# Performance work log

Measured on AMD Instinct MI355X. Metric: run time of the kernel, lower is better.

Reference implementation:

```python
import math
import jax, jax.numpy as jnp
from jax import lax

D_MODEL = 2048
BATCH = 4
SEQ = 4096
DEPTH = 2

GRID_W = 64
CTX_LEN = 256
ATTN_WIDTH = D_MODEL // 2
DA_HEAD_DIM = 128
DA_HEADS = ATTN_WIDTH // (2 * DA_HEAD_DIM)
SSM_WIDTH = D_MODEL // 4
SSM_GROUP = 16
SSM_GROUPS = SSM_WIDTH // SSM_GROUP
SSM_STATE = 64
FOURIER_WIDTH = D_MODEL - ATTN_WIDTH - SSM_WIDTH
FOURIER_HEADS = 4
FOURIER_GROUP = FOURIER_WIDTH // FOURIER_HEADS
MIX_WIDTH = ATTN_WIDTH + SSM_WIDTH + FOURIER_WIDTH
IN_WIDTH = 3 * ATTN_WIDTH + SSM_WIDTH + FOURIER_WIDTH
D_FF = -(-8 * D_MODEL // (3 * 256)) * 256
N_MOD = 6
Q_BLOCK = 128
ROPE_BASE = 10000.0
ROPE_PAIRS = DA_HEAD_DIM // 4
NORM_EPS = 1e-6
SUBLN_EPS = 1e-5
DT_MIN = 1e-3
DT_MAX = 1e-1
C_SCALE = 0.5


def rmsnorm(x, g, eps=NORM_EPS):
    xf = x.astype(jnp.float32)
    y = xf * lax.rsqrt(jnp.mean(xf * xf, axis=-1, keepdims=True) + eps)
    return (y * g.astype(jnp.float32)).astype(x.dtype)


def rope_tables(n_tokens):
    rows = n_tokens // GRID_W
    r = jnp.broadcast_to(jnp.arange(rows, dtype=jnp.float32)[:, None], (rows, GRID_W)).reshape(-1)
    col = jnp.broadcast_to(jnp.arange(GRID_W, dtype=jnp.float32)[None, :], (rows, GRID_W)).reshape(-1)
    inv = ROPE_BASE ** (-jnp.arange(ROPE_PAIRS, dtype=jnp.float32) / ROPE_PAIRS)
    ang = jnp.stack([r[:, None] * inv, col[:, None] * inv], axis=1)
    return jnp.cos(ang), jnp.sin(ang)


def apply_rope2d(x, cos, sin):
    b, t, h, m, d = x.shape
    xf = x.astype(jnp.float32).reshape(b, t, h, m, 2, 2, ROPE_PAIRS)
    x1, x2 = xf[..., 0, :], xf[..., 1, :]
    cs = cos[None, :, None, None]
    sn = sin[None, :, None, None]
    out = jnp.stack([x1 * cs - x2 * sn, x2 * cs + x1 * sn], axis=-2)
    return out.reshape(b, t, h, m, d).astype(x.dtype)


def diff_attend(q, k, v, lam):
    s = jnp.einsum('bqhcd,bkhcd->bhcqk', q, k).astype(jnp.float32) * (DA_HEAD_DIM ** -0.5)
    p = jax.nn.softmax(s, axis=-1)
    a = p[:, :, 0] - lam * p[:, :, 1]
    return jnp.einsum('bhqk,bkhe->bqhe', a.astype(v.dtype), v)


def diff_attention(q, k, v, qc, kc, vc, lam_q1, lam_k1, lam_q2, lam_k2, g_subln, lam_init, cos, sin, need_ctx):
    f32 = jnp.float32
    b, t = q.shape[:2]
    lam = (jnp.exp(jnp.sum(lam_q1.astype(f32) * lam_k1.astype(f32)))
           - jnp.exp(jnp.sum(lam_q2.astype(f32) * lam_k2.astype(f32))) + lam_init)
    q = apply_rope2d(q, cos, sin)
    k = apply_rope2d(k, cos, sin)
    k_all = jnp.concatenate([kc, k], axis=1)
    v_all = jnp.concatenate([vc, v], axis=1)
    nq = t // Q_BLOCK
    qb = q.reshape(b, nq, Q_BLOCK, DA_HEADS, 2, DA_HEAD_DIM).swapaxes(0, 1)
    o = lax.map(lambda blk: diff_attend(blk, k_all, v_all, lam), qb)
    o = o.swapaxes(0, 1).reshape(b, t, DA_HEADS, 2 * DA_HEAD_DIM)

    def finish(o_):
        return (rmsnorm(o_, g_subln, SUBLN_EPS) * (1.0 - lam_init)).reshape(o_.shape[0], o_.shape[1], ATTN_WIDTH)

    out = finish(o)
    out_c = finish(diff_attend(qc, kc, vc, lam)) if need_ctx else None
    return out, out_c


def _scan_combine(left, right):
    a1, b1 = left
    a2, b2 = right
    return a1 * a2, a2 * b1 + b2


def linear_recurrence(a_bar, bu, reverse):
    a_full = jnp.broadcast_to(a_bar, bu.shape)
    return lax.associative_scan(_scan_combine, (a_full, bu), reverse=reverse, axis=1)[1]


def s5_bidirectional(u, uc, a_re, a_im, log_dt, b_re, b_im, c_re, c_im, d_skip, w_glu, b_glu, need_ctx):
    f32 = jnp.float32
    bsz, t = u.shape[:2]
    ug = u.astype(f32).reshape(bsz, t, SSM_GROUPS, SSM_GROUP)
    ucg = uc.astype(f32).reshape(bsz, uc.shape[1], SSM_GROUPS, SSM_GROUP)
    dsk = d_skip.astype(f32).reshape(SSM_GROUPS, SSM_GROUP)
    y = dsk * ug
    yc = dsk * ucg if need_ctx else None
    u_cplx = ug.astype(jnp.complex64)
    uc_cplx = ucg.astype(jnp.complex64)
    for direction in range(2):
        rev = direction == 1
        lam_a = lax.complex(a_re[direction].astype(f32), a_im[direction].astype(f32))
        dt = jnp.exp(log_dt[direction].astype(f32))[:, None]
        a_bar = jnp.exp(lam_a * dt)
        b_bar = ((a_bar - 1.0) / lam_a)[:, :, None] * lax.complex(b_re[direction].astype(f32), b_im[direction].astype(f32))
        c_mat = lax.complex(c_re[direction].astype(f32), c_im[direction].astype(f32))
        h_ctx = linear_recurrence(a_bar, jnp.einsum('btgh,gph->btgp', uc_cplx, b_bar), rev)
        h0 = h_ctx[:, 0] if rev else h_ctx[:, -1]
        bu = jnp.einsum('btgh,gph->btgp', u_cplx, b_bar)
        edge = -1 if rev else 0
        bu = bu.at[:, edge].add(a_bar * h0)
        h = linear_recurrence(a_bar, bu, rev)
        y = y + jnp.real(jnp.einsum('btgp,ghp->btgh', h, c_mat))
        if need_ctx:
            yc = yc + jnp.real(jnp.einsum('btgp,ghp->btgh', h_ctx, c_mat))

    def glu(yy):
        g = jax.nn.gelu(yy.reshape(yy.shape[0], yy.shape[1], SSM_WIDTH))
        return g * jax.nn.sigmoid(g @ w_glu.astype(f32) + b_glu.astype(f32))

    out = glu(y).astype(u.dtype)
    out_c = glu(yc).astype(uc.dtype) if need_ctx else None
    return out, out_c


def fourier_mix(u, w_four, b_four):
    bsz, t = u.shape[:2]
    ug = u.astype(jnp.float32).reshape(bsz, t, FOURIER_HEADS, FOURIER_GROUP)
    mixed = jnp.real(jnp.fft.fft2(ug, axes=(1, 3), norm='ortho')).astype(u.dtype)
    out = jnp.einsum('btgc,gcd->btgd', mixed, w_four) + b_four
    return out.reshape(bsz, t, FOURIER_WIDTH)


def split_in(z):
    b, t = z.shape[:2]
    q = z[..., :ATTN_WIDTH].reshape(b, t, DA_HEADS, 2, DA_HEAD_DIM)
    k = z[..., ATTN_WIDTH:2 * ATTN_WIDTH].reshape(b, t, DA_HEADS, 2, DA_HEAD_DIM)
    v = z[..., 2 * ATTN_WIDTH:3 * ATTN_WIDTH].reshape(b, t, DA_HEADS, 2 * DA_HEAD_DIM)
    u_ssm = z[..., 3 * ATTN_WIDTH:3 * ATTN_WIDTH + SSM_WIDTH]
    u_four = z[..., 3 * ATTN_WIDTH + SSM_WIDTH:]
    return q, k, v, u_ssm, u_four


def swiglu(h, w_gate, w_up, w_down):
    return (jax.nn.silu(h @ w_gate) * (h @ w_up)) @ w_down


def setup_inputs(seed: int = 0) -> dict:
    key = jax.random.key(seed)
    ks = jax.random.split(key, 32)
    f32 = jnp.float32
    L, D, G, P, H = DEPTH, D_MODEL, SSM_GROUPS, SSM_STATE, SSM_GROUP

    def nrm(k, shape, scale):
        return jax.random.normal(k, shape, f32) * scale

    n_idx = jnp.arange(P, dtype=f32)
    return {
        'x': nrm(ks[0], (BATCH, SEQ, D), 1.0),
        'c': nrm(ks[1], (BATCH, D), 1.0),
        'ctx': nrm(ks[2], (BATCH, CTX_LEN, D), 1.0),
        'c_ctx': nrm(ks[3], (D,), 1.0),
        'w_mod': nrm(ks[4], (L, D, N_MOD * D), D ** -0.5),
        'b_mod': nrm(ks[5], (L, N_MOD * D), 0.01),
        'g_mix_pre': 1.0 + nrm(ks[6], (L, D), 0.02),
        'g_mix_post': 1.0 + nrm(ks[7], (L, D), 0.02),
        'g_ffn_pre': 1.0 + nrm(ks[8], (L, D), 0.02),
        'g_ffn_post': 1.0 + nrm(ks[9], (L, D), 0.02),
        'w_in': nrm(ks[10], (L, D, IN_WIDTH), D ** -0.5),
        'w_out': nrm(ks[11], (L, MIX_WIDTH, D), MIX_WIDTH ** -0.5),
        'lam_q1': nrm(ks[12], (L, DA_HEAD_DIM), 0.1),
        'lam_k1': nrm(ks[13], (L, DA_HEAD_DIM), 0.1),
        'lam_q2': nrm(ks[14], (L, DA_HEAD_DIM), 0.1),
        'lam_k2': nrm(ks[15], (L, DA_HEAD_DIM), 0.1),
        'g_subln': 1.0 + nrm(ks[16], (L, 2 * DA_HEAD_DIM), 0.02),
        'ssm_a_re': -0.5 + nrm(ks[17], (L, 2, G, P), 0.01),
        'ssm_a_im': math.pi * n_idx + nrm(ks[18], (L, 2, G, P), 0.01),
        'ssm_log_dt': jax.random.uniform(ks[19], (L, 2, G), f32, minval=math.log(DT_MIN), maxval=math.log(DT_MAX)),
        'ssm_b_re': nrm(ks[20], (L, 2, G, P, H), (2 * H) ** -0.5),
        'ssm_b_im': nrm(ks[21], (L, 2, G, P, H), (2 * H) ** -0.5),
        'ssm_c_re': nrm(ks[22], (L, 2, G, H, P), C_SCALE),
        'ssm_c_im': nrm(ks[23], (L, 2, G, H, P), C_SCALE),
        'ssm_d': nrm(ks[24], (L, SSM_WIDTH), 1.0),
        'w_glu': nrm(ks[25], (L, SSM_WIDTH, SSM_WIDTH), SSM_WIDTH ** -0.5),
        'b_glu': nrm(ks[26], (L, SSM_WIDTH), 0.01),
        'w_four': nrm(ks[27], (L, FOURIER_HEADS, FOURIER_GROUP, FOURIER_GROUP), FOURIER_GROUP ** -0.5),
        'b_four': nrm(ks[28], (L, FOURIER_HEADS, FOURIER_GROUP), 0.01),
        'w_gate': nrm(ks[29], (L, D, D_FF), D ** -0.5),
        'w_up': nrm(ks[30], (L, D, D_FF), D ** -0.5),
        'w_down': nrm(ks[31], (L, D_FF, D), D_FF ** -0.5),
    }


def reference(x, c, ctx, c_ctx, w_mod, b_mod, g_mix_pre, g_mix_post, g_ffn_pre, g_ffn_post, w_in, w_out,
              lam_q1, lam_k1, lam_q2, lam_k2, g_subln, ssm_a_re, ssm_a_im, ssm_log_dt, ssm_b_re, ssm_b_im,
              ssm_c_re, ssm_c_im, ssm_d, w_glu, b_glu, w_four, b_four, w_gate, w_up, w_down):
    n_tok = x.shape[1]
    cos, sin = rope_tables(n_tok)
    xl, xc = x, ctx
    for l in range(DEPTH):
        need_ctx = l < DEPTH - 1
        lam_init = 0.8 - 0.6 * math.exp(-0.3 * l)
        m = (jax.nn.silu(c) @ w_mod[l] + b_mod[l]).reshape(c.shape[0], 1, N_MOD, D_MODEL)
        mc = (jax.nn.silu(c_ctx) @ w_mod[l] + b_mod[l]).reshape(1, 1, N_MOD, D_MODEL)

        h = rmsnorm(xl, g_mix_pre[l]) * (1.0 + m[:, :, 1]) + m[:, :, 0]
        hc = rmsnorm(xc, g_mix_pre[l]) * (1.0 + mc[:, :, 1]) + mc[:, :, 0]
        q, k, v, u_ssm, u_four = split_in(h @ w_in[l])
        qc, kc, vc, uc_ssm, uc_four = split_in(hc @ w_in[l])
        att, att_c = diff_attention(q, k, v, qc, kc, vc, lam_q1[l], lam_k1[l], lam_q2[l], lam_k2[l],
                                    g_subln[l], lam_init, cos, sin, need_ctx)
        ssm, ssm_c = s5_bidirectional(u_ssm, uc_ssm, ssm_a_re[l], ssm_a_im[l], ssm_log_dt[l], ssm_b_re[l],
                                      ssm_b_im[l], ssm_c_re[l], ssm_c_im[l], ssm_d[l], w_glu[l], b_glu[l], need_ctx)
        four = fourier_mix(u_four, w_four[l], b_four[l])
        mix = jnp.concatenate([att, ssm, four], axis=-1) @ w_out[l]
        xl = xl + m[:, :, 2] * rmsnorm(mix, g_mix_post[l])

        f = swiglu(rmsnorm(xl, g_ffn_pre[l]) * (1.0 + m[:, :, 4]) + m[:, :, 3], w_gate[l], w_up[l], w_down[l])
        xl = xl + m[:, :, 5] * rmsnorm(f, g_ffn_post[l])

        if need_ctx:
            four_c = fourier_mix(uc_four, w_four[l], b_four[l])
            mix_c = jnp.concatenate([att_c, ssm_c, four_c], axis=-1) @ w_out[l]
            xc = xc + mc[:, :, 2] * rmsnorm(mix_c, g_mix_post[l])
            fc = swiglu(rmsnorm(xc, g_ffn_pre[l]) * (1.0 + mc[:, :, 4]) + mc[:, :, 3], w_gate[l], w_up[l], w_down[l])
            xc = xc + mc[:, :, 5] * rmsnorm(fc, g_ffn_post[l])
    return xl
```

## Files before the change

### kernel.hip

```cpp
#include <hip/hip_runtime.h>
#include <hip/hip_cooperative_groups.h>
#include <cstdio>
#include <cstdint>
namespace cg = cooperative_groups;

typedef unsigned short bf16_t;
using bf16x8 = __attribute__((ext_vector_type(8))) short;
using s16x4  = __attribute__((ext_vector_type(4))) short;
using f32x4  = __attribute__((ext_vector_type(4))) float;
using f32x16 = __attribute__((ext_vector_type(16))) float;
using u32x4  = __attribute__((ext_vector_type(4))) unsigned;
using u32x2  = __attribute__((ext_vector_type(2))) unsigned;
#define LAS __attribute__((address_space(3)))

constexpr int NB = 4, SEQ = 4096, CTXL = 256, TPB = SEQ + CTXL  , TT = NB * TPB  ;
constexpr int DM = 2048, NIN = 4608, DFF = 5632, NMODC = 6 * DM  ;
constexpr int NTHREADS = 512, SHM_BYTES = 131072;

constexpr size_t al256(size_t x) { return (x + 255) / 256 * 256; }
constexpr size_t OFF_X    = 0;
constexpr size_t OFF_WIN  = OFF_X + (size_t)TT * DM * 4;
constexpr size_t OFF_WOUT = OFF_WIN + (size_t)NIN * DM * 2;
constexpr size_t OFF_WGU  = OFF_WOUT + (size_t)DM * DM * 2;
constexpr size_t OFF_WD   = OFF_WGU + (size_t)2 * DFF * DM * 2;
// ... 125 lines not shown
      E(acc, cur, wr, wc, fr2, fq2); }
    if (!has_next) break;
#pragma unroll
    for (int a = 0; a < 2; ++a)
#pragma unroll
      for (int b = 0; b < 2; ++b)
#pragma unroll
        for (int m = 0; m < 4; ++m)
#pragma unroll
          for (int n = 0; n < 2; ++n) acc[a][b][m][n] = (f32x4){0.f, 0.f, 0.f, 0.f};
    cur = nxt; cA = nA; cB = nB; ++ui;
    if (wr == 1) PG8_BAR;
  }
  PG8_WAIT_V(0);
  PG8_BAR;
#undef PG8_SA
#undef PG8_SB
#undef PG8_STAGE
#undef PG8_LDA
#undef PG8_LDB
#undef PG8_MMA
#undef PG8_WAIT_V
#undef PG8_WAIT_L
#undef PG8_BAR
#undef PG8_SCHED
}
}

namespace at {
constexpr int D = 128, NW = 8, QBLK = 32, KVBLK = 64;
constexpr float SCALE = 0.088388347648318440f;
constexpr float THR = 8.f;
constexpr int LDQ = 1024, LDK = 1024, LDV = 1024, LDO = 2048;
constexpr size_t SHM_V = KVBLK * D * 2, SHM_K = KVBLK * D * 2;
#define KSWZ(row, colB) ((row) * 256 + ((colB) ^ (((row) & 7) << 4)))
#define SBAR() __builtin_amdgcn_sched_barrier(0)
__device__ __forceinline__ int crow(int r, int hi) { return (r & 3) + 8 * (r >> 2) + 4 * hi; }
__device__ __forceinline__ void partialSM(f32x16& p0, f32x16& p1, float& m_reg, float& mn, float& alpha) {
  constexpr float C = SCALE * 1.4426950408889634f;
  float pmax = p0[0];
#pragma unroll
  for (int r = 1; r < 16; ++r) pmax = fmaxf(pmax, p0[r]);
#pragma unroll
  for (int r = 0; r < 16; ++r) pmax = fmaxf(pmax, p1[r]);
  { auto rr = __builtin_amdgcn_permlane32_swap(__float_as_uint(pmax), __float_as_uint(pmax), false, false);
    pmax = fmaxf(__uint_as_float(rr[0]), __uint_as_float(rr[1])); }
  if (__builtin_expect(__all(pmax - m_reg <= THR / SCALE), 1)) { mn = m_reg; alpha = 1.f; }
  else { mn = fmaxf(m_reg, pmax); alpha = __builtin_amdgcn_exp2f((m_reg - mn) * C); m_reg = mn; }
  float mnC = -mn * C;
#pragma unroll
  for (int r = 0; r < 16; ++r) p0[r] = fmaf(p0[r], C, mnC);
#pragma unroll
  for (int r = 0; r < 16; ++r) p1[r] = fmaf(p1[r], C, mnC);
#pragma unroll
  for (int r = 0; r < 16; ++r) p0[r] = __builtin_amdgcn_exp2f(p0[r]);
}
__device__ __forceinline__ void finishSM(f32x16& p0, f32x16& p1, float alpha, float& l_reg, bf16x8& pa0, bf16x8& pa1, bf16x8& pa2, bf16x8& pa3) {
#pragma unroll
  for (int r = 0; r < 16; ++r) p1[r] = __builtin_amdgcn_exp2f(p1[r]);
  float ps = 0;
#pragma unroll
  for (int r = 0; r < 16; ++r) ps += p0[r];
#pragma unroll
  for (int r = 0; r < 16; ++r) ps += p1[r];
  { auto rr = __builtin_amdgcn_permlane32_swap(__float_as_uint(ps), __float_as_uint(ps), false, false);
    ps = __uint_as_float(rr[0]) + __uint_as_float(rr[1]); }
  l_reg = l_reg * alpha + ps;
#define PK4(P, BASE, OUT) do { unsigned a0 = cvtpk(P[BASE + 0], P[BASE + 1]), a1 = cvtpk(P[BASE + 2], P[BASE + 3]);   \
    unsigned b0 = cvtpk(P[BASE + 4], P[BASE + 5]), b1 = cvtpk(P[BASE + 6], P[BASE + 7]);                              \
    auto r0 = __builtin_amdgcn_permlane32_swap(a0, b0, false, false); auto r1 = __builtin_amdgcn_permlane32_swap(a1, b1, false, false); \
    u32x4 w = {r0[0], r1[0], r0[1], r1[1]}; OUT = *reinterpret_cast<bf16x8*>(&w); } while (0)
  PK4(p0, 0, pa0); PK4(p0, 8, pa1); PK4(p1, 0, pa2); PK4(p1, 8, pa3);
#undef PK4
}
__device__ __forceinline__ void qkt(f32x16& p0, f32x16& p1, const char* Ks, const bf16x8* qr, int r32, int hi) {
  p0 = f32x16{}; p1 = f32x16{};
#pragma unroll
  for (int d0 = 0; d0 < 8; ++d0) { int cb = (d0 * 16 + hi * 8) * 2;
    bf16x8 b0 = *reinterpret_cast<const bf16x8*>(Ks + KSWZ(r32, cb));
    bf16x8 b1 = *reinterpret_cast<const bf16x8*>(Ks + KSWZ(32 + r32, cb));
    p0 = __builtin_amdgcn_mfma_f32_32x32x16_bf16(b0, qr[d0], p0, 0, 0, 0);
    p1 = __builtin_amdgcn_mfma_f32_32x32x16_bf16(b1, qr[d0], p1, 0, 0, 0); }
}
__device__ __forceinline__ int v_st(int k, int c) { const int kk = (k & ~0xC) | ((k & 4) << 1) | ((k & 8) >> 1); return ((kk >> 3) * 4 + (c >> 5)) * 512 + ((kk & 7) * 32 + (c & 31)) * 2; }
__device__ __forceinline__ int v_rd_base(int lane) { return ((lane & 3) << 3) | (((lane >> 2) & 3) << 6) | (((lane >> 4) & 1) << 5) | (((lane >> 5) & 1) << 8); }
constexpr int v_rd_off(int d0, int ks, int half) { return d0 * 512 + ks * 4096 + half * 2048; }
template <int OFF> __device__ __forceinline__ s16x4 tr_read(int vb) {
  s16x4 r; asm volatile("ds_read_b64_tr_b16 %0, %1 offset:%2" : "=&v"(r) : "v"(vb), "i"(OFF) : "memory"); return r;
}
template <int D0> __device__ __forceinline__ void pv_one(f32x16& od, int vb, bf16x8 pa0, bf16x8 pa1, bf16x8 pa2, bf16x8 pa3) {
  const s16x4 l0 = tr_read<v_rd_off(D0, 0, 0)>(vb), h0 = tr_read<v_rd_off(D0, 0, 1)>(vb), l1 = tr_read<v_rd_off(D0, 1, 0)>(vb), h1 = tr_read<v_rd_off(D0, 1, 1)>(vb);
  const s16x4 l2 = tr_read<v_rd_off(D0, 2, 0)>(vb), h2 = tr_read<v_rd_off(D0, 2, 1)>(vb), l3 = tr_read<v_rd_off(D0, 3, 0)>(vb), h3 = tr_read<v_rd_off(D0, 3, 1)>(vb);
  asm volatile("s_waitcnt lgkmcnt(0)" ::: "memory"); SBAR();
#define PK(L, H) (bf16x8){L[0], L[1], L[2], L[3], H[0], H[1], H[2], H[3]}
  od = __builtin_amdgcn_mfma_f32_32x32x16_bf16(pa0, PK(l0, h0), od, 0, 0, 0);
  od = __builtin_amdgcn_mfma_f32_32x32x16_bf16(pa1, PK(l1, h1), od, 0, 0, 0);
  od = __builtin_amdgcn_mfma_f32_32x32x16_bf16(pa2, PK(l2, h2), od, 0, 0, 0);
  od = __builtin_amdgcn_mfma_f32_32x32x16_bf16(pa3, PK(l3, h3), od, 0, 0, 0);
#undef PK
}
__device__ __forceinline__ void pv_d0(f32x16* o, int vb, bf16x8 pa0, bf16x8 pa1, bf16x8 pa2, bf16x8 pa3) {
  pv_one<0>(o[0], vb, pa0, pa1, pa2, pa3); pv_one<1>(o[1], vb, pa0, pa1, pa2, pa3); pv_one<2>(o[2], vb, pa0, pa1, pa2, pa3); pv_one<3>(o[3], vb, pa0, pa1, pa2, pa3);
}
__device__ __forceinline__ void body(const bf16_t* __restrict__ Qb, const bf16_t* __restrict__ Kh, const bf16_t* __restrict__ Vh, bf16_t* __restrict__ Ob, int seq, char* lds) {
  int tid_ = threadIdx.x; asm volatile("" : "+v"(tid_));
  const int tid = tid_, wid = tid >> 6, lane = tid & 63, r32 = lane & 31, hi = lane >> 5;
  char* V_lds = lds; char* K_lds = lds + 2 * SHM_V;
  float* ws = (float*)(lds + 2 * SHM_V + 2 * SHM_K) + wid * 64; float* li_l = ws; float* al_l = ws + 32;
  float m_reg = -1e30f, l_reg = 0; f32x16 o[4] = {}; bf16x8 qr[8];
  const bf16_t* Qw = Qb + (long)(wid * QBLK + r32) * LDQ + hi * 8;
#pragma unroll
  for (int d0 = 0; d0 < 8; ++d0) qr[d0] = *reinterpret_cast<const bf16x8*>(Qw + d0 * 16);
  const int sr = tid >> 4, sc = (tid & 15) * 8, vst0 = v_st(sr, sc), vst1 = v_st(32 + sr, sc);
  const int vb0 = (int)(uintptr_t)(LAS char*)V_lds + v_rd_base(lane);
  bf16x8 sA_vs0, sA_vs1, sA_ks0, sA_ks1, sB_vs0, sB_vs1, sB_ks0, sB_ks1;
#define SLOAD(S, k0) do { S##_vs0 = *reinterpret_cast<const bf16x8*>(&Vh[(long)((k0) + sr) * LDV + sc]); S##_vs1 = *reinterpret_cast<const bf16x8*>(&Vh[(long)((k0) + 32 + sr) * LDV + sc]); \
    S##_ks0 = *reinterpret_cast<const bf16x8*>(&Kh[(long)((k0) + sr) * LDK + sc]); S##_ks1 = *reinterpret_cast<const bf16x8*>(&Kh[(long)((k0) + 32 + sr) * LDK + sc]); } while (0)
#define SWRITE(b, S) do { *(bf16x8*)(V_lds + (b) * SHM_V + vst0) = S##_vs0; *(bf16x8*)(V_lds + (b) * SHM_V + vst1) = S##_vs1; int kc = sc * 2; \
    *(bf16x8*)(K_lds + (b) * SHM_K + KSWZ(sr, kc)) = S##_ks0; *(bf16x8*)(K_lds + (b) * SHM_K + KSWZ(32 + sr, kc)) = S##_ks1; } while (0)
#define SWAIT() asm volatile("s_waitcnt vmcnt(4)" ::: "memory")
#define RESC(a) do { if (__any((a) < 1.f)) { if (hi == 0) al_l[r32] = (a); asm volatile("s_waitcnt lgkmcnt(0)" ::: "memory"); \
    for (int d = 0; d < 4; ++d) for (int r = 0; r < 16; ++r) o[d][r] *= al_l[crow(r, hi)]; } } while (0)
  f32x16 pA0, pA1, pB0, pB1; float mnA, mnB, alA, alB; bf16x8 pa0, pa1, pa2, pa3; const int NT = seq / KVBLK;
  SLOAD(sA, 0); asm volatile("s_waitcnt vmcnt(0)" ::: "memory"); SWRITE(0, sA); __syncthreads();
  qkt(pA0, pA1, K_lds, qr, r32, hi); partialSM(pA0, pA1, m_reg, mnA, alA);
  SLOAD(sB, KVBLK); if (2 < NT) SLOAD(sA, 2 * KVBLK);
  SWAIT(); SWRITE(1, sB); __syncthreads();
  for (int j = 1; j + 1 < NT; j += 2) {
    SBAR(); qkt(pB0, pB1, K_lds + SHM_K, qr, r32, hi);
    finishSM(pA0, pA1, alA, l_reg, pa0, pa1, pa2, pa3); SBAR();
    SLOAD(sB, (j + 2) * KVBLK); SBAR();
    pv_d0(o, vb0, pa0, pa1, pa2, pa3); partialSM(pB0, pB1, m_reg, mnB, alB);
    __syncthreads(); SWAIT(); SWRITE(0, sA);
    RESC(alB); __syncthreads();
    SBAR(); qkt(pA0, pA1, K_lds, qr, r32, hi);
    finishSM(pB0, pB1, alB, l_reg, pa0, pa1, pa2, pa3); SBAR();
    if (j + 3 < NT) SLOAD(sA, (j + 3) * KVBLK); SBAR();
    pv_d0(o, vb0 + (int)SHM_V, pa0, pa1, pa2, pa3); partialSM(pA0, pA1, m_reg, mnA, alA);
    __syncthreads(); SWAIT(); SWRITE(1, sB);
    RESC(alA); __syncthreads();
  }
  SBAR(); qkt(pB0, pB1, K_lds + SHM_K, qr, r32, hi);
  finishSM(pA0, pA1, alA, l_reg, pa0, pa1, pa2, pa3); SBAR();
  pv_d0(o, vb0, pa0, pa1, pa2, pa3); partialSM(pB0, pB1, m_reg, mnB, alB);
  __syncthreads(); RESC(alB);
  finishSM(pB0, pB1, alB, l_reg, pa0, pa1, pa2, pa3); SBAR();
  pv_d0(o, vb0 + (int)SHM_V, pa0, pa1, pa2, pa3);
  if (hi == 0) li_l[r32] = l_reg; asm volatile("s_waitcnt lgkmcnt(0)" ::: "memory");
  float rli[16];
#pragma unroll
  for (int r = 0; r < 16; ++r) rli[r] = __builtin_amdgcn_rcpf(li_l[crow(r, hi)]);
  bf16_t* Ow = Ob + (long)(wid * QBLK) * LDO;
#pragma unroll
  for (int r = 0; r < 16; ++r) { int orow = crow(r, hi);
#pragma unroll
    for (int d0 = 0; d0 < 4; ++d0) Ow[(long)orow * LDO + d0 * 32 + r32] = (bf16_t)(cvtpk(o[d0][r] * rli[r], 0.f) & 0xffff); }
#undef SLOAD
#undef SWRITE
#undef SWAIT
#undef RESC
  __syncthreads();
}
}

struct Ctx {
  int tid, wid, lane, blk, nblk, gwave, nwave; long gtid, nthr;
};

__device__ __forceinline__ const float* modp(const Params& p, int l, int v, int j) { return (const float*)(p.ws + OFF_MOD) + ((size_t)(l * 5 + v) * NMODC + (size_t)j * DM); }

__device__ __forceinline__ void convert_weights(const Params& p, const Ctx& c, int l, float* lds) {
  constexpr int T0 = 14 * 32, T1 = 8 * 32, T2 = 44 * 32, T3 = 8 * 88, T4 = 2 * 8, TALL = T0 + T1 + T2 + T3 + T4;
  for (int it = c.blk; it < TALL; it += c.nblk) {
    int mat, ti = it;
    if (ti < T0) mat = 0; else if ((ti -= T0) < T1) mat = 1; else if ((ti -= T1) < T2) mat = 2; else if ((ti -= T2) < T3) mat = 3; else { ti -= T3; mat = 4; }
    const float* src; long ld; bf16_t* dst; long dld; int nkt;
    if (mat == 0) { src = p.w_in + (size_t)l * DM * 4096; ld = 4096; dst = (bf16_t*)(p.ws + OFF_WIN); dld = DM; nkt = 32; }
    else if (mat == 1) { src = p.w_out + (size_t)l * DM * DM; ld = DM; dst = (bf16_t*)(p.ws + OFF_WOUT); dld = DM; nkt = 32; }
    else if (mat == 2) { src = p.w_gate + (size_t)l * DM * DFF; ld = DFF; dst = (bf16_t*)(p.ws + OFF_WGU); dld = DM; nkt = 32; }
    else if (mat == 3) { src = p.w_down + (size_t)l * DFF * DM; ld = DM; dst = (bf16_t*)(p.ws + OFF_WD); dld = DFF; nkt = 88; }
    else { src = p.w_glu + (size_t)l * 512 * 512; ld = 512; dst = (bf16_t*)(p.ws + OFF_WGLU); dld = 512; nkt = 8; }
    const int n0 = (ti / nkt) * 256, k0 = (ti % nkt) * 64;
    {
      const int nn = c.tid & 255, kk0 = c.tid >> 8, np = n0 + nn; int scol = np;
      if (mat == 0) { if (np < 2048) scol = (np & ~0x30) | ((np & 16) << 1) | ((np & 32) >> 1); }
      else if (mat == 2) { const int pn = np >> 8, bj = (np >> 7) & 1; scol = pn * 128 + (np & 127); if (bj) src = p.w_up + (size_t)l * DM * DFF; }
      const float* sp = src + (size_t)(k0 + kk0) * ld + scol; float v[32];
#pragma unroll
      for (int i = 0; i < 32; ++i) v[i] = sp[(size_t)(2 * i) * ld];
#pragma unroll
      for (int i = 0; i < 32; ++i) lds[(kk0 + 2 * i) * 257 + nn] = v[i];
    }
    __syncthreads();
    {
      const int kc = (c.tid & 7) * 8;
#pragma unroll
      for (int j = 0; j < 4; ++j) { const int nn = (c.tid >> 3) + 64 * j; float v[8];
#pragma unroll
        for (int i = 0; i < 8; ++i) v[i] = lds[(kc + i) * 257 + nn];
        u32x4 w = {cvtpk(v[0], v[1]), cvtpk(v[2], v[3]), cvtpk(v[4], v[5]), cvtpk(v[6], v[7])};
        *(u32x4*)(dst + (size_t)(n0 + nn) * dld + k0 + kc) = w; }
    }
    __syncthreads();
  }
}

__device__ __forceinline__ void fold_four(const Params& p, const Ctx& c, int l, float* lds) {
  float* WlT = lds;
  float* Wc = lds + 128 * 68;
  const float* wcs = (const float*)(p.ws + OFF_WCS) + (size_t)l * 2 * 4 * 128 * 128;
  bf16_t* dstb = (bf16_t*)(p.ws + OFF_WIN);
  for (int u = c.blk; u < 256; u += c.nblk) {
    const int kt = u & 31, cs = (u >> 5) & 1, g = u >> 6, k0 = kt * 64;
    const float* src = p.w_in + (size_t)l * DM * 4096 + 3584 + g * 128;
    for (int i = c.tid; i < 64 * 128; i += NTHREADS) { const int kk = i >> 7, cc = i & 127; WlT[cc * 68 + kk] = src[(size_t)(k0 + kk) * 4096 + cc]; }
    const float* wsrc = wcs + (size_t)(cs * 4 + g) * 128 * 128;
    for (int i = c.tid; i < 128 * 128; i += NTHREADS) Wc[i] = wsrc[i];
    __syncthreads();
    const int kq = c.tid & 15, dq = c.tid >> 4;
    f32x4 acc[4] = {};
    for (int cc = 0; cc < 128; ++cc) {
      const f32x4 a = *(const f32x4*)(WlT + cc * 68 + kq * 4), w = *(const f32x4*)(Wc + cc * 128 + dq * 4);
#pragma unroll
      for (int di = 0; di < 4; ++di) acc[di] += a * w[di];
    }
#pragma unroll
    for (int di = 0; di < 4; ++di) { u32x2 o = {cvtpk(acc[di][0], acc[di][1]), cvtpk(acc[di][2], acc[di][3])};
      *(u32x2*)(dstb + (size_t)(3584 + cs * 512 + g * 128 + dq * 4 + di) * DM + k0 + kq * 4) = o; }
    __syncthreads();
  }
}


__device__ __forceinline__ void ssm_tables(const Params& p, const Ctx& c) {
  float2* PW = (float2*)(p.ws + OFF_PW); float2* BB = (float2*)(p.ws + OFF_BB);
  for (long i = c.gtid; i < 2L * 32 * 2 * 64; i += c.nthr) { const int pp = (int)(i & 63), idx = (int)(i >> 6);
    const int d = idx & 1, g = (idx >> 1) & 31, l = idx >> 6, iidx = (l * 2 + d) * 32 + g;
    const float lre = p.ssm_a_re[iidx * 64 + pp], lim = p.ssm_a_im[iidx * 64 + pp], dt = expf(p.ssm_log_dt[iidx]);
    float ar = 1.f, ai = 0.f;
    for (int j = 0; j <= 32; ++j) { const float mag = expf(lre * dt * (float)j); float sn, cs; my_sincos(lim * dt * (float)j, sn, cs);
      PW[((size_t)idx * 33 + j) * 64 + pp] = make_float2(mag * cs, mag * sn); if (j == 1) { ar = mag * cs; ai = mag * sn; } }
    const float nr = ar - 1.f, ni = ai, den = 1.f / (lre * lre + lim * lim), cr = (nr * lre + ni * lim) * den, ci = (ni * lre - nr * lim) * den;
    const float* br = p.ssm_b_re + ((size_t)iidx * 64 + pp) * 16; const float* bi = p.ssm_b_im + ((size_t)iidx * 64 + pp) * 16;
// ... 307 lines not shown
#pragma unroll
      for (int m = 0; m < 4; ++m) { const int row = pm * 256 + ai * 128 + wr * 64 + m * 16 + fr;
#pragma unroll
        for (int bj = 0; bj < 2; ++bj)
#pragma unroll
          for (int n = 0; n < 2; ++n) { const int col = pn * 256 + bj * 128 + wc * 32 + n * 16 + fq * 4; const f32x4 z = acc[ai][bj][m][n] + *(const f32x4*)(bg + col);
            const u32x2 gw = *(const u32x2*)(Gg + (size_t)row * 512 + col);
            const float g0 = __uint_as_float(gw[0] << 16), g1 = __uint_as_float(gw[0] & 0xffff0000u), g2 = __uint_as_float(gw[1] << 16), g3 = __uint_as_float(gw[1] & 0xffff0000u);
            u32x2 w = {cvtpk(g0 * sigmoidf_(z[0]), g1 * sigmoidf_(z[1])), cvtpk(g2 * sigmoidf_(z[2]), g3 * sigmoidf_(z[3]))};
            *(u32x2*)(Cat + (size_t)row * DM + 1024 + col) = w; } }
  }
};
__device__ __forceinline__ void phase_glu(const Params& p, const Ctx& c, int l, bool last, LAS unsigned char* lds) {
  SchedMN S; S.A = p.ws + OFF_Z2 + Z2_GG; S.B = p.ws + OFF_WGLU; S.strA = (size_t)256 * 512 * 2; S.strB = (size_t)256 * 512 * 2; S.blk = c.blk; S.nblk = c.nblk;
  S.nM = last ? 64 : 68; S.latonly = last ? 1 : 0; S.nN = 2; S.pn0 = 0; S.nextra = 0;
  EpiGlu E; E.Gg = (const bf16_t*)(p.ws + OFF_Z2 + Z2_GG); E.Cat = (bf16_t*)(p.ws + OFF_Z2 + Z2_CAT); E.bg = p.b_glu + (size_t)l * 512;
  gm::gemm_phase<true>(lds, 512, 512, 512, S, E);
}

struct EpiF32 {
  bf16_t* O;
  __device__ __forceinline__ void operator()(const Acc& acc, const gm::Unit& u, int wr, int wc, int fr, int fq) const {
    bf16_t* dst = O + (size_t)u.pm * 256 * DM + u.pn * 256 + wc * 32 + fq * 4;
#pragma unroll
    for (int ai = 0; ai < 2; ++ai)
#pragma unroll
      for (int m = 0; m < 4; ++m) { bf16_t* dr = dst + (size_t)(ai * 128 + wr * 64 + m * 16 + fr) * DM;
#pragma unroll
        for (int bj = 0; bj < 2; ++bj)
#pragma unroll
          for (int n = 0; n < 2; ++n) { const f32x4 v = acc[ai][bj][m][n]; u32x2 w = {cvtpk(v[0], v[1]), cvtpk(v[2], v[3])}; *(u32x2*)(dr + bj * 128 + n * 16) = w; } }
  }
};
struct SchedSplit { const char *A, *B; size_t strA, strB, kbytes; int nunits, blk, nblk;
  __device__ __forceinline__ bool next(int i, gm::Unit& u) const { const int it = i * nblk + blk; if (it >= nunits) return false; u.pm = it; u.pn = 0; return true; }
  __device__ __forceinline__ const char* pA(const gm::Unit& u) const { const int tile = u.pm & 31, sp = u.pm >> 5; return A + (size_t)((tile >> 3) * 17) * strA + sp * kbytes; }
  __device__ __forceinline__ const char* pB(const gm::Unit& u) const { const int tile = u.pm & 31, sp = u.pm >> 5; return B + (size_t)(tile & 7) * strB + sp * kbytes; } };
struct EpiAcc { bf16_t* SLAB;
  __device__ __forceinline__ void operator()(const Acc& acc, const gm::Unit& u, int wr, int wc, int fr, int fq) const { const int tile = u.pm & 31, sp = u.pm >> 5;
    bf16_t* dst = SLAB + ((size_t)sp * NB * CTXL + (tile >> 3) * 256) * DM + (tile & 7) * 256 + wc * 32 + fq * 4;
#pragma unroll
    for (int ai = 0; ai < 2; ++ai)
#pragma unroll
      for (int m = 0; m < 4; ++m) { bf16_t* dr = dst + (size_t)(ai * 128 + wr * 64 + m * 16 + fr) * DM;
#pragma unroll
        for (int bj = 0; bj < 2; ++bj)
#pragma unroll
          for (int n = 0; n < 2; ++n) { const f32x4 v = acc[ai][bj][m][n]; u32x2 w = {cvtpk(v[0], v[1]), cvtpk(v[2], v[3])}; *(u32x2*)(dr + bj * 128 + n * 16) = w; } }
  } };
template <int KK, int NSPLIT>
__device__ __forceinline__ void phase_gemm_f32out(const Params& p, const Ctx& c, bool last, const char* A, const char* W, char* outp, char* slab, LAS unsigned char* lds) {
  SchedMN S; S.A = A; S.B = W; S.strA = (size_t)256 * KK * 2; S.strB = (size_t)256 * KK * 2; S.blk = c.blk; S.nblk = c.nblk;
  S.nM = 64; S.latonly = 1; S.nN = 8; S.pn0 = 0; S.nextra = 0;
  EpiF32 E; E.O = (bf16_t*)outp;
  gm::gemm_phase<true>(lds, KK, KK, KK, S, E);
  if (!last) { const SchedSplit S2{A, W, (size_t)256 * KK * 2, (size_t)256 * KK * 2, (size_t)(KK / NSPLIT) * 2, 32 * NSPLIT, c.blk, c.nblk}; const EpiAcc E2{(bf16_t*)slab};
    gm::gemm_phase<true>(lds, KK, KK, KK / NSPLIT, S2, E2); }
}

struct EpiGU {
  bf16_t* ACT;
  __device__ __forceinline__ void operator()(const Acc& acc, const gm::Unit& u, int wr, int wc, int fr, int fq) const {
    bf16_t* dst = ACT + (size_t)u.pm * 256 * DFF + u.pn * 128 + wc * 32 + fq * 4;
#pragma unroll
    for (int ai = 0; ai < 2; ++ai)
#pragma unroll
      for (int m = 0; m < 4; ++m) { bf16_t* dr = dst + (size_t)(ai * 128 + wr * 64 + m * 16 + fr) * DFF;
#pragma unroll
        for (int n = 0; n < 2; ++n) { const f32x4 g = acc[ai][0][m][n], uu = acc[ai][1][m][n];
          u32x2 w = {cvtpk(g[0] * sigmoidf_(g[0]) * uu[0], g[1] * sigmoidf_(g[1]) * uu[1]), cvtpk(g[2] * sigmoidf_(g[2]) * uu[2], g[3] * sigmoidf_(g[3]) * uu[3])};
          *(u32x2*)(dr + n * 16) = w; } }
  }
};
__device__ __forceinline__ void phase_gemm_gu(const Params& p, const Ctx& c, bool last, LAS unsigned char* lds) {
  SchedMN S; S.A = p.ws + OFF_HN; S.B = p.ws + OFF_WGU; S.strA = (size_t)256 * DM * 2; S.strB = (size_t)256 * DM * 2; S.blk = c.blk; S.nblk = c.nblk;
  S.nM = last ? 64 : 68; S.latonly = last ? 1 : 0; S.nN = 44; S.pn0 = 0; S.nextra = 0;
  EpiGU E; E.ACT = (bf16_t*)(p.ws + OFF_Z2);
  gm::gemm_phase<true>(lds, DM, DM, DM, S, E);
}

__device__ __forceinline__ void phase_attn(const Params& p, const Ctx& c, int l, char* lds) {
  const bf16_t* Qb = (const bf16_t*)(p.ws + OFF_Z1 + Z1_Q); const bf16_t* Kb = (const bf16_t*)(p.ws + OFF_Z1 + Z1_K); const bf16_t* Vb = (const bf16_t*)(p.ws + OFF_Z1 + Z1_V);
  bf16_t* O = (bf16_t*)(p.ws + OFF_HN);
  const int ntot = (l == 0) ? 1024 + 64 : 1024;
  for (int v = c.blk; v < ntot; v += c.nblk) {
    int combo, qb, seq;
    if (v < 1024) { const int rd = v >> 8, w = v & 255; combo = rd * 16 + (w & 7) * 2 + ((w >> 3) >> 4); qb = 1 + ((w >> 3) & 15); seq = TPB; }
    else { combo = v - 1024; qb = 0; seq = CTXL; }
    const int e = combo & 1, mp = (combo >> 1) & 1, h = (combo >> 2) & 3, b = combo >> 4;
    const size_t r0 = (size_t)b * TPB;
    at::body(Qb + (r0 + qb * 256) * 1024 + (h * 2 + mp) * 128, Kb + r0 * 1024 + (h * 2 + mp) * 128, Vb + r0 * 1024 + h * 256 + e * 128,
             O + (r0 + qb * 256) * DM + (h * 2 + mp) * 256 + e * 128, seq, lds);
  }
}

__device__ __forceinline__ void phase_combine(const Params& p, const Ctx& c, int l, bool last) {
  const bf16_t* O = (const bf16_t*)(p.ws + OFF_HN); bf16_t* Cat = (bf16_t*)(p.ws + OFF_Z2 + Z2_CAT);
  const float* FC = (const float*)(p.ws + OFF_Z2 + Z2_FC); const float* FS = (const float*)(p.ws + OFF_Z2 + Z2_FS);
  const float lam_init = 0.8f - 0.6f * expf(-0.3f * (float)l);
  float lam;
  { const float a1 = p.lam_q1[l * 128 + c.lane] * p.lam_k1[l * 128 + c.lane] + p.lam_q1[l * 128 + 64 + c.lane] * p.lam_k1[l * 128 + 64 + c.lane];
    const float a2 = p.lam_q2[l * 128 + c.lane] * p.lam_k2[l * 128 + c.lane] + p.lam_q2[l * 128 + 64 + c.lane] * p.lam_k2[l * 128 + 64 + c.lane];
    lam = expf(wave_sum(a1)) - expf(wave_sum(a2)) + lam_init; }
  const f32x4 gs = *(const f32x4*)(p.g_subln + (size_t)l * 256 + c.lane * 4);
  for (int row = c.gwave; row < TT; row += c.nwave) { const int t = row % TPB; if (last && t < CTXL) continue;
    const bf16_t* orow = O + (size_t)row * DM; bf16_t* crow_ = Cat + (size_t)row * DM;
#pragma unroll
    for (int h = 0; h < 4; ++h) { const u32x2 a = *(const u32x2*)(orow + (h * 2) * 256 + c.lane * 4), bq = *(const u32x2*)(orow + (h * 2 + 1) * 256 + c.lane * 4);
      f32x4 o; o[0] = __uint_as_float(a[0] << 16) - lam * __uint_as_float(bq[0] << 16); o[1] = __uint_as_float(a[0] & 0xffff0000u) - lam * __uint_as_float(bq[0] & 0xffff0000u);
      o[2] = __uint_as_float(a[1] << 16) - lam * __uint_as_float(bq[1] << 16); o[3] = __uint_as_float(a[1] & 0xffff0000u) - lam * __uint_as_float(bq[1] & 0xffff0000u);
      const float ss = wave_sum(o[0] * o[0] + o[1] * o[1] + o[2] * o[2] + o[3] * o[3]); const float r = rsqrtf(ss * (1.f / 256.f) + 1e-5f) * (1.f - lam_init);
      o = o * r * gs; u32x2 w = {cvtpk(o[0], o[1]), cvtpk(o[2], o[3])}; *(u32x2*)(crow_ + h * 256 + c.lane * 4) = w; }
#pragma unroll
    for (int q = 0; q < 2; ++q) { const int col = q * 256 + c.lane * 4; const size_t o5 = (size_t)row * 512 + col;
      const f32x4 f = *(const f32x4*)(FC + o5) - *(const f32x4*)(FS + o5) + *(const f32x4*)(p.b_four + (size_t)l * 512 + col);
      u32x2 wf = {cvtpk(f[0], f[1]), cvtpk(f[2], f[3])}; *(u32x2*)(crow_ + 1536 + col) = wf; }
  }
}


#define XB_TMO      128
#define XB_XCNT(j)  (256  + 64 * (j))
#define XB_XSUB(j)  (1280 + 64 * (j))
#define XB_XGEN(j)  (2304 + 64 * (j))
#define XB_TOP      3328
#define XB_TOPGEN   3392
#define XCD_BAR_WORDS 3456
#define XB_SPIN_CAP (1u << 18)
__device__ __forceinline__ unsigned xb_ld(unsigned* p)              { return __hip_atomic_load(p, __ATOMIC_RELAXED, __HIP_MEMORY_SCOPE_AGENT); }
__device__ __forceinline__ unsigned xb_add(unsigned* p, unsigned v) { return __hip_atomic_fetch_add(p, v, __ATOMIC_RELAXED, __HIP_MEMORY_SCOPE_AGENT); }
__device__ __forceinline__ unsigned xb_xcc_id() { return (unsigned)__builtin_amdgcn_s_getreg((3 << 11) | 20) & 0xFu; }
#define XB_SPIN(cond, bar) do { unsigned _sp = 0; while (cond) { __builtin_amdgcn_s_sleep(1); \
    if ((++_sp & 255u) == 0u) { if (xb_ld(&(bar)[XB_TMO])) break; if (_sp > XB_SPIN_CAP) { atomicAdd(&(bar)[XB_TMO], 1u); break; } } } } while (0)
struct XcdBarrier { unsigned* bar; unsigned x; volatile LAS unsigned* st; };
__device__ __forceinline__ XcdBarrier xcd_barrier_post(unsigned* bar, volatile LAS unsigned* st) {
  XcdBarrier b; b.bar = bar; b.x = xb_xcc_id(); b.st = st;
  if (threadIdx.x == 0) (void)xb_add(&bar[XB_XCNT(b.x)], 1u);
  return b;
}
__device__ __forceinline__ void xcd_barrier_complete(unsigned* bar, unsigned x, unsigned& nloc, unsigned& nx) {
  const unsigned G = gridDim.x * gridDim.y * gridDim.z;
  unsigned sum, cnt, mine, sp = 0u;
  for (;;) {
    sum = 0u; cnt = 0u; mine = 0u;
#pragma unroll
    for (unsigned j = 0; j < 16; ++j) { const unsigned c = xb_ld(&bar[XB_XCNT(j)]); sum += c; cnt += (c > 0u) ? 1u : 0u; mine = (j == x) ? c : mine; }
    if (sum == G) break;
    __builtin_amdgcn_s_sleep(1);
    if ((++sp & 255u) == 0u) { if (xb_ld(&bar[XB_TMO])) break; if (sp > XB_SPIN_CAP) { atomicAdd(&bar[XB_TMO], 1u); break; } }
  }
  nloc = mine > 0u ? mine : 1u; nx = cnt > 0u ? cnt : 1u;
}
__device__ __forceinline__ void xcd_barrier(const XcdBarrier& b) {
  asm volatile("s_waitcnt vmcnt(0)" ::: "memory");
  __syncthreads();
  if (threadIdx.x == 0) {
    unsigned* bar = b.bar;
    __builtin_amdgcn_s_waitcnt(0);
    unsigned nloc = b.st[0], nx = b.st[1];
    if (nloc == 0u) { xcd_barrier_complete(bar, b.x, nloc, nx); b.st[0] = nloc; b.st[1] = nx; }
    const unsigned old = xb_add(&bar[XB_XSUB(b.x)], 1u);
    const unsigned gen = old / nloc;
    if (old + 1u == (gen + 1u) * nloc) {
      __builtin_amdgcn_fence(__ATOMIC_RELEASE, "agent");
      asm volatile("s_waitcnt vmcnt(0)" ::: "memory");
      const unsigned og = xb_add(&bar[XB_TOP], 1u);
      const unsigned tg = og / nx;
      if (og + 1u == (tg + 1u) * nx) xb_add(&bar[XB_TOPGEN], 1u);
      else XB_SPIN(xb_ld(&bar[XB_TOPGEN]) == tg, bar);
      __builtin_amdgcn_fence(__ATOMIC_ACQUIRE, "agent");
      xb_add(&bar[XB_XGEN(b.x)], 1u);
      asm volatile("s_waitcnt vmcnt(0)" ::: "memory");
    } else {
      XB_SPIN(xb_ld(&bar[XB_XGEN(b.x)]) == gen, bar);
      __builtin_amdgcn_fence(__ATOMIC_ACQUIRE, "agent");
// ... 89 lines not shown
```

Measured before the change: 5.835 ms.

## Process full 256-wide V per attention block with direct global-to-LDS staging

Each attention work item now covers both 128-wide halves of the value head, 256 columns in all, so QK^T and softmax run once per block instead of twice. The number of work items is halved and the output accumulators double to 8 tiles. K/V staging now uses global_load_lds (direct global-to-LDS) with precomputed swizzled offsets, replacing register staging. The software-pipelined two-tile loop is replaced by a simpler single-tile loop with a prefetch. The cost is higher register pressure from the doubled accumulators, a larger V LDS buffer, and fewer blocks to spread across the device.

```diff
diff --git a/kernel.hip b/kernel.hip
--- a/kernel.hip
+++ b/kernel.hip
@@ -231,9 +231,9 @@
     p0 = __builtin_amdgcn_mfma_f32_32x32x16_bf16(b0, qr[d0], p0, 0, 0, 0);
     p1 = __builtin_amdgcn_mfma_f32_32x32x16_bf16(b1, qr[d0], p1, 0, 0, 0); }
 }
-__device__ __forceinline__ int v_st(int k, int c) { const int kk = (k & ~0xC) | ((k & 4) << 1) | ((k & 8) >> 1); return ((kk >> 3) * 4 + (c >> 5)) * 512 + ((kk & 7) * 32 + (c & 31)) * 2; }
+__device__ __forceinline__ int v_st(int k, int c) { const int kk = (k & ~0xC) | ((k & 4) << 1) | ((k & 8) >> 1); return ((kk >> 3) * 8 + (c >> 5)) * 512 + ((kk & 7) * 32 + (c & 31)) * 2; }
 __device__ __forceinline__ int v_rd_base(int lane) { return ((lane & 3) << 3) | (((lane >> 2) & 3) << 6) | (((lane >> 4) & 1) << 5) | (((lane >> 5) & 1) << 8); }
-constexpr int v_rd_off(int d0, int ks, int half) { return d0 * 512 + ks * 4096 + half * 2048; }
+constexpr int v_rd_off(int d0, int ks, int half) { return d0 * 512 + ks * 8192 + half * 4096; }
 template <int OFF> __device__ __forceinline__ s16x4 tr_read(int vb) {
   s16x4 r; asm volatile("ds_read_b64_tr_b16 %0, %1 offset:%2" : "=&v"(r) : "v"(vb), "i"(OFF) : "memory"); return r;
 }
@@ -248,53 +248,48 @@
   od = __builtin_amdgcn_mfma_f32_32x32x16_bf16(pa3, PK(l3, h3), od, 0, 0, 0);
 #undef PK
 }
-__device__ __forceinline__ void pv_d0(f32x16* o, int vb, bf16x8 pa0, bf16x8 pa1, bf16x8 pa2, bf16x8 pa3) {
-  pv_one<0>(o[0], vb, pa0, pa1, pa2, pa3); pv_one<1>(o[1], vb, pa0, pa1, pa2, pa3); pv_one<2>(o[2], vb, pa0, pa1, pa2, pa3); pv_one<3>(o[3], vb, pa0, pa1, pa2, pa3);
-}
 __device__ __forceinline__ void body(const bf16_t* __restrict__ Qb, const bf16_t* __restrict__ Kh, const bf16_t* __restrict__ Vh, bf16_t* __restrict__ Ob, int seq, char* lds) {
   int tid_ = threadIdx.x; asm volatile("" : "+v"(tid_));
   const int tid = tid_, wid = tid >> 6, lane = tid & 63, r32 = lane & 31, hi = lane >> 5;
-  char* V_lds = lds; char* K_lds = lds + 2 * SHM_V;
-  float* ws = (float*)(lds + 2 * SHM_V + 2 * SHM_K) + wid * 64; float* li_l = ws; float* al_l = ws + 32;
-  float m_reg = -1e30f, l_reg = 0; f32x16 o[4] = {}; bf16x8 qr[8];
+  constexpr int SV = 64 * 256 * 2, SK = 64 * 128 * 2;
+  char* V_lds = lds; char* K_lds = lds + 2 * SV;
+  float* ws = (float*)(lds + 2 * SV + 2 * SK) + wid * 64; float* li_l = ws; float* al_l = ws + 32;
+  float m_reg = -1e30f, l_reg = 0; f32x16 o[8] = {}; bf16x8 qr[8];
   const bf16_t* Qw = Qb + (long)(wid * QBLK + r32) * LDQ + hi * 8;
 #pragma unroll
   for (int d0 = 0; d0 < 8; ++d0) qr[d0] = *reinterpret_cast<const bf16x8*>(Qw + d0 * 16);
-  const int sr = tid >> 4, sc = (tid & 15) * 8, vst0 = v_st(sr, sc), vst1 = v_st(32 + sr, sc);
+  const int wu = __builtin_amdgcn_readfirstlane(wid);
+  int koff[2], voff[4];
+#pragma unroll
+  for (int q = 0; q < 2; ++q) { const int row = 4 * (wu * 2 + q) + (lane >> 4); koff[q] = row * LDK + ((((lane & 15) << 4) ^ ((row & 7) << 4)) >> 1); }
+#pragma unroll
+  for (int q = 0; q < 4; ++q) { const int s = 2 * (wu * 4 + q) + (lane >> 5), kk = (s >> 3) * 8 + ((lane & 31) >> 2), k = (kk & ~0xC) | ((kk & 4) << 1) | ((kk & 8) >> 1);
+    voff[q] = k * LDV + (s & 7) * 32 + (lane & 3) * 8; }
   const int vb0 = (int)(uintptr_t)(LAS char*)V_lds + v_rd_base(lane);
-  bf16x8 sA_vs0, sA_vs1, sA_ks0, sA_ks1, sB_vs0, sB_vs1, sB_ks0, sB_ks1;
-#define SLOAD(S, k0) do { S##_vs0 = *reinterpret_cast<const bf16x8*>(&Vh[(long)((k0) + sr) * LDV + sc]); S##_vs1 = *reinterpret_cast<const bf16x8*>(&Vh[(long)((k0) + 32 + sr) * LDV + sc]); \
-    S##_ks0 = *reinterpret_cast<const bf16x8*>(&Kh[(long)((k0) + sr) * LDK + sc]); S##_ks1 = *reinterpret_cast<const bf16x8*>(&Kh[(long)((k0) + 32 + sr) * LDK + sc]); } while (0)
-#define SWRITE(b, S) do { *(bf16x8*)(V_lds + (b) * SHM_V + vst0) = S##_vs0; *(bf16x8*)(V_lds + (b) * SHM_V + vst1) = S##_vs1; int kc = sc * 2; \
-    *(bf16x8*)(K_lds + (b) * SHM_K + KSWZ(sr, kc)) = S##_ks0; *(bf16x8*)(K_lds + (b) * SHM_K + KSWZ(32 + sr, kc)) = S##_ks1; } while (0)
-#define SWAIT() asm volatile("s_waitcnt vmcnt(4)" ::: "memory")
-#define RESC(a) do { if (__any((a) < 1.f)) { if (hi == 0) al_l[r32] = (a); asm volatile("s_waitcnt lgkmcnt(0)" ::: "memory"); \
-    for (int d = 0; d < 4; ++d) for (int r = 0; r < 16; ++r) o[d][r] *= al_l[crow(r, hi)]; } } while (0)
-  f32x16 pA0, pA1, pB0, pB1; float mnA, mnB, alA, alB; bf16x8 pa0, pa1, pa2, pa3; const int NT = seq / KVBLK;
-  SLOAD(sA, 0); asm volatile("s_waitcnt vmcnt(0)" ::: "memory"); SWRITE(0, sA); __syncthreads();
-  qkt(pA0, pA1, K_lds, qr, r32, hi); partialSM(pA0, pA1, m_reg, mnA, alA);
-  SLOAD(sB, KVBLK); if (2 < NT) SLOAD(sA, 2 * KVBLK);
-  SWAIT(); SWRITE(1, sB); __syncthreads();
-  for (int j = 1; j + 1 < NT; j += 2) {
-    SBAR(); qkt(pB0, pB1, K_lds + SHM_K, qr, r32, hi);
-    finishSM(pA0, pA1, alA, l_reg, pa0, pa1, pa2, pa3); SBAR();
-    SLOAD(sB, (j + 2) * KVBLK); SBAR();
-    pv_d0(o, vb0, pa0, pa1, pa2, pa3); partialSM(pB0, pB1, m_reg, mnB, alB);
-    __syncthreads(); SWAIT(); SWRITE(0, sA);
-    RESC(alB); __syncthreads();
-    SBAR(); qkt(pA0, pA1, K_lds, qr, r32, hi);
-    finishSM(pB0, pB1, alB, l_reg, pa0, pa1, pa2, pa3); SBAR();
-    if (j + 3 < NT) SLOAD(sA, (j + 3) * KVBLK); SBAR();
-    pv_d0(o, vb0 + (int)SHM_V, pa0, pa1, pa2, pa3); partialSM(pA0, pA1, m_reg, mnA, alA);
-    __syncthreads(); SWAIT(); SWRITE(1, sB);
-    RESC(alA); __syncthreads();
-  }
-  SBAR(); qkt(pB0, pB1, K_lds + SHM_K, qr, r32, hi);
-  finishSM(pA0, pA1, alA, l_reg, pa0, pa1, pa2, pa3); SBAR();
-  pv_d0(o, vb0, pa0, pa1, pa2, pa3); partialSM(pB0, pB1, m_reg, mnB, alB);
-  __syncthreads(); RESC(alB);
-  finishSM(pB0, pB1, alB, l_reg, pa0, pa1, pa2, pa3); SBAR();
-  pv_d0(o, vb0 + (int)SHM_V, pa0, pa1, pa2, pa3);
+  LAS char* Vl = (LAS char*)V_lds; LAS char* Kl = (LAS char*)K_lds;
+#define STAGE(b, k0) do { const bf16_t* kg = Kh + (long)(k0) * LDK; const bf16_t* vg = Vh + (long)(k0) * LDV; \
+    _Pragma("unroll") for (int q = 0; q < 2; ++q) __builtin_amdgcn_global_load_lds((const unsigned*)(kg + koff[q]), (LAS unsigned*)(Kl + (b) * SK + (wu * 2 + q) * 1024), 16, 0, 0); \
+    _Pragma("unroll") for (int q = 0; q < 4; ++q) __builtin_amdgcn_global_load_lds((const unsigned*)(vg + voff[q]), (LAS unsigned*)(Vl + (b) * SV + (wu * 4 + q) * 1024), 16, 0, 0); } while (0)
+  const int NT = seq / KVBLK;
+  STAGE(0, 0);
+  asm volatile("s_waitcnt vmcnt(0) lgkmcnt(0)" ::: "memory"); __builtin_amdgcn_s_barrier(); asm volatile("" ::: "memory");
+  for (int j = 0; j < NT; ++j) {
+    const int b = j & 1;
+    f32x16 p0, p1; float mn, al; bf16x8 pa0, pa1, pa2, pa3;
+    if (j + 1 < NT) STAGE(b ^ 1, (j + 1) * KVBLK);
+    SBAR(); qkt(p0, p1, K_lds + b * SK, qr, r32, hi);
+    partialSM(p0, p1, m_reg, mn, al);
+    if (__any(al < 1.f)) { if (hi == 0) al_l[r32] = al; asm volatile("s_waitcnt lgkmcnt(0)" ::: "memory");
+#pragma unroll
+      for (int d = 0; d < 8; ++d)
+#pragma unroll
+        for (int r = 0; r < 16; ++r) o[d][r] *= al_l[crow(r, hi)]; }
+    finishSM(p0, p1, al, l_reg, pa0, pa1, pa2, pa3); SBAR();
+    const int vb = vb0 + b * SV;
+    pv_one<0>(o[0], vb, pa0, pa1, pa2, pa3); pv_one<1>(o[1], vb, pa0, pa1, pa2, pa3); pv_one<2>(o[2], vb, pa0, pa1, pa2, pa3); pv_one<3>(o[3], vb, pa0, pa1, pa2, pa3);
+    pv_one<4>(o[4], vb, pa0, pa1, pa2, pa3); pv_one<5>(o[5], vb, pa0, pa1, pa2, pa3); pv_one<6>(o[6], vb, pa0, pa1, pa2, pa3); pv_one<7>(o[7], vb, pa0, pa1, pa2, pa3);
+    asm volatile("s_waitcnt vmcnt(0) lgkmcnt(0)" ::: "memory"); __builtin_amdgcn_s_barrier(); asm volatile("" ::: "memory");
+  }
   if (hi == 0) li_l[r32] = l_reg; asm volatile("s_waitcnt lgkmcnt(0)" ::: "memory");
   float rli[16];
 #pragma unroll
@@ -303,11 +298,8 @@
 #pragma unroll
   for (int r = 0; r < 16; ++r) { int orow = crow(r, hi);
 #pragma unroll
-    for (int d0 = 0; d0 < 4; ++d0) Ow[(long)orow * LDO + d0 * 32 + r32] = (bf16_t)(cvtpk(o[d0][r] * rli[r], 0.f) & 0xffff); }
-#undef SLOAD
-#undef SWRITE
-#undef SWAIT
-#undef RESC
+    for (int d0 = 0; d0 < 8; ++d0) Ow[(long)orow * LDO + d0 * 32 + r32] = (bf16_t)(cvtpk(o[d0][r] * rli[r], 0.f) & 0xffff); }
+#undef STAGE
   __syncthreads();
 }
 }
@@ -781,15 +773,15 @@
 __device__ __forceinline__ void phase_attn(const Params& p, const Ctx& c, int l, char* lds) {
   const bf16_t* Qb = (const bf16_t*)(p.ws + OFF_Z1 + Z1_Q); const bf16_t* Kb = (const bf16_t*)(p.ws + OFF_Z1 + Z1_K); const bf16_t* Vb = (const bf16_t*)(p.ws + OFF_Z1 + Z1_V);
   bf16_t* O = (bf16_t*)(p.ws + OFF_HN);
-  const int ntot = (l == 0) ? 1024 + 64 : 1024;
+  const int ntot = (l == 0) ? 512 + 32 : 512;
   for (int v = c.blk; v < ntot; v += c.nblk) {
     int combo, qb, seq;
-    if (v < 1024) { const int rd = v >> 8, w = v & 255; combo = rd * 16 + (w & 7) * 2 + ((w >> 3) >> 4); qb = 1 + ((w >> 3) & 15); seq = TPB; }
-    else { combo = v - 1024; qb = 0; seq = CTXL; }
-    const int e = combo & 1, mp = (combo >> 1) & 1, h = (combo >> 2) & 3, b = combo >> 4;
+    if (v < 512) { const int rd = v >> 8, w = v & 255; combo = rd * 16 + (w & 7) * 2 + ((w >> 3) >> 4); qb = 1 + ((w >> 3) & 15); seq = TPB; }
+    else { combo = v - 512; qb = 0; seq = CTXL; }
+    const int mp = combo & 1, h = (combo >> 1) & 3, b = combo >> 3;
     const size_t r0 = (size_t)b * TPB;
-    at::body(Qb + (r0 + qb * 256) * 1024 + (h * 2 + mp) * 128, Kb + r0 * 1024 + (h * 2 + mp) * 128, Vb + r0 * 1024 + h * 256 + e * 128,
-             O + (r0 + qb * 256) * DM + (h * 2 + mp) * 256 + e * 128, seq, lds);
+    at::body(Qb + (r0 + qb * 256) * 1024 + (h * 2 + mp) * 128, Kb + r0 * 1024 + (h * 2 + mp) * 128, Vb + r0 * 1024 + h * 256,
+             O + (r0 + qb * 256) * DM + (h * 2 + mp) * 256, seq, lds);
   }
 }
 
```

Measured after the change: 5.352 ms. 1.09x faster.
